# Kernel tuning notes

Hardware: AMD Instinct MI355X
Metric: run time of the kernel (lower is better)

The kernel has to match this reference:

```python
import jax, jax.numpy as jnp
from jax import lax

D_MODEL = 2048
BATCH = 4
SEQ = 4096
DEPTH = 4

GRID_W = 64
CTX_LEN = 256
N_MIXERS = 2
N_RET_LAYERS = (DEPTH + 1) // 2
N_MLA_LAYERS = DEPTH // 2

RET_HEADS = 8
RET_DK = D_MODEL // RET_HEADS
RET_DV = 2 * D_MODEL // RET_HEADS
RET_CHUNK = 128
RET_ROPE_BASE = 10000.0
GN_EPS = 1e-6

MLA_HEADS = 16
MLA_Q_LORA = 512
MLA_KV_LORA = 512
MLA_D_NOPE = 128
MLA_D_ROPE = 64
MLA_D_V = 128
MLA_Q_BLOCK = 128
MLA_SCALE = (MLA_D_NOPE + MLA_D_ROPE) ** -0.5
AXIAL_ROPE_BASE = 10000.0
RMS_EPS = 1e-6

FFN_HIDDEN = (((8 * D_MODEL + 2) // 3) + 255) // 256 * 256

DEEPNORM_ALPHA = (2 * DEPTH) ** 0.25
DEEPNORM_BETA = (8 * DEPTH) ** -0.25
LN_EPS = 1e-5


def layer_norm(x, g, b):
    xf = x.astype(jnp.float32)
    mu = jnp.mean(xf, axis=-1, keepdims=True)
    var = jnp.mean(jnp.square(xf - mu), axis=-1, keepdims=True)
    return ((xf - mu) * lax.rsqrt(var + LN_EPS) * g + b).astype(x.dtype)


def rms_norm(x, g):
    xf = x.astype(jnp.float32)
    return (xf * lax.rsqrt(jnp.mean(jnp.square(xf), axis=-1, keepdims=True) + RMS_EPS) * g).astype(x.dtype)


def rope_tables(pos, inv_freq):
    ang = pos.astype(jnp.float32)[:, None] * inv_freq[None, :]
    return jnp.cos(ang), jnp.sin(ang)


def apply_rope(x, cos, sin):
    x1, x2 = jnp.split(x, 2, axis=-1)
    c = cos[:, None, :]
    s = sin[:, None, :]
    return jnp.concatenate([x1 * c - x2 * s, x1 * s + x2 * c], axis=-1).astype(x.dtype)


def apply_rope_2d(x, row_cos, row_sin, col_cos, col_sin):
    xr, xc = jnp.split(x, 2, axis=-1)
    return jnp.concatenate([apply_rope(xr, row_cos, row_sin), apply_rope(xc, col_cos, col_sin)], axis=-1)


def modulation(cond, w, b):
    return jnp.split(jax.nn.silu(cond) @ w + b, 6, axis=-1)


def retention_chunkwise(q, k, v, log_gamma, s0):
    B, H, N, dk = q.shape
    dv = v.shape[-1]
    C = RET_CHUNK
    nc = N // C

    def to_chunks(t):
        return t.reshape(B, H, nc, C, t.shape[-1]).transpose(2, 0, 1, 3, 4)

    idx = jnp.arange(C, dtype=jnp.float32)
    diff = idx[:, None] - idx[None, :]
    intra = jnp.where(diff >= 0, jnp.exp(log_gamma[:, None, None] * jnp.maximum(diff, 0.0)), 0.0)
    q_dec = jnp.exp(log_gamma[:, None] * (idx + 1.0))[:, :, None]
    k_dec = jnp.exp(log_gamma[:, None] * (C - 1.0 - idx))[:, :, None]
    c_dec = jnp.exp(log_gamma * C)[:, None, None]

    def step(S, qkv):
        qc, kc, vc = qkv
        scores = jnp.einsum('bhid,bhjd->bhij', qc, kc) * intra
        o = jnp.einsum('bhij,bhjv->bhiv', scores, vc) + jnp.einsum('bhid,bhdv->bhiv', qc * q_dec, S)
        S = S * c_dec + jnp.einsum('bhjd,bhjv->bhdv', kc * k_dec, vc)
        return S, o

    S, o = lax.scan(step, s0, (to_chunks(q), to_chunks(k), to_chunks(v)))
    return o.transpose(1, 2, 0, 3, 4).reshape(B, H, N, dv), S


def head_group_norm(o):
    mu = jnp.mean(o, axis=-1, keepdims=True)
    var = jnp.mean(jnp.square(o - mu), axis=-1, keepdims=True)
    o = (o - mu) * lax.rsqrt(var + GN_EPS)
    B, H, N, dv = o.shape
    return o.transpose(0, 2, 1, 3).reshape(B, N, H * dv)


def retention_mixer(u_x, u_c, ret_cos, ret_sin, w_qkv, w_g, decay_logit, w_o, ctx_out):
    H, dk, dv = RET_HEADS, RET_DK, RET_DV

    def project(u):
        B, N, _ = u.shape
        q, k, v = jnp.split(u @ w_qkv, [H * dk, 2 * H * dk], axis=-1)
        return q.reshape(B, N, H, dk), k.reshape(B, N, H, dk) * (dk ** -0.5), v.reshape(B, N, H, dv)

    def heads_first(t):
        return t.astype(jnp.float32).transpose(0, 2, 1, 3)

    q_x, k_x, v_x = project(u_x)
    q_x = apply_rope(q_x, ret_cos, ret_sin)
    k_x = apply_rope(k_x, ret_cos, ret_sin)
    q_x, k_x, v_x = heads_first(q_x), heads_first(k_x), heads_first(v_x)
    q_c, k_c, v_c = project(u_c)
    q_c, k_c, v_c = heads_first(q_c), heads_first(k_c), heads_first(v_c)

    log_gamma = jax.nn.log_sigmoid(decay_logit.astype(jnp.float32))
    s0 = jnp.zeros((q_x.shape[0], H, dk, dv), jnp.float32)
    flip = lambda t: jnp.flip(t, axis=2)
    oc_f, sc_f = retention_chunkwise(q_c, k_c, v_c, log_gamma[0], s0)
    ox_f, _ = retention_chunkwise(q_x, k_x, v_x, log_gamma[0], sc_f)
    oc_b, sc_b = retention_chunkwise(flip(q_c), flip(k_c), flip(v_c), log_gamma[1], s0)
    ox_b, _ = retention_chunkwise(flip(q_x), flip(k_x), flip(v_x), log_gamma[1], sc_b)

    def combine(u, o_f, o_b):
        g_f, g_b = jnp.split(u @ w_g, 2, axis=-1)
        y = (jax.nn.silu(g_f) * head_group_norm(o_f).astype(u.dtype)
             + jax.nn.silu(g_b) * head_group_norm(o_b).astype(u.dtype))
        return y @ w_o

    y_x = combine(u_x, ox_f, flip(ox_b))
    y_c = combine(u_c, oc_f, flip(oc_b)) if ctx_out else None
    return y_x, y_c


def mla_attend(qn, qr, kn, kr, v):
    s = jnp.einsum('bqhd,bkhd->bhqk', qn, kn) + jnp.einsum('bqhd,bkd->bhqk', qr, kr)
    p = jax.nn.softmax(s.astype(jnp.float32) * MLA_SCALE, axis=-1)
    return jnp.einsum('bhqk,bkhd->bqhd', p.astype(v.dtype), v)


def mla_block_attention(qn, qr, kn, kr, v):
    B, N, H, _ = qn.shape
    nb = N // MLA_Q_BLOCK

    def blocks(t):
        return t.reshape(B, nb, MLA_Q_BLOCK, *t.shape[2:]).swapaxes(0, 1)

    o = lax.map(lambda qs: mla_attend(qs[0], qs[1], kn, kr, v), (blocks(qn), blocks(qr)))
    return o.swapaxes(0, 1).reshape(B, N, H, MLA_D_V)


def mla_mixer(u_x, u_c, row_cos, row_sin, col_cos, col_sin,
              w_dq, g_q, w_uq, w_dkv, g_kv, w_ukv, w_o, ctx_out):
    H, dn, dr, dv = MLA_HEADS, MLA_D_NOPE, MLA_D_ROPE, MLA_D_V

    def queries(u):
        B, N, _ = u.shape
        q = (rms_norm(u @ w_dq, g_q) @ w_uq).reshape(B, N, H, dn + dr)
        return q[..., :dn], q[..., dn:]

    def keys_values(u):
        B, N, _ = u.shape
        ckv = u @ w_dkv
        c_kv = rms_norm(ckv[..., :MLA_KV_LORA], g_kv)
        kr = ckv[..., MLA_KV_LORA:]
        kv = (c_kv @ w_ukv).reshape(B, N, H, dn + dv)
        return kv[..., :dn], kr, kv[..., dn:]

    qn_x, qr_x = queries(u_x)
    qr_x = apply_rope_2d(qr_x, row_cos, row_sin, col_cos, col_sin)
    kn_x, kr_x, v_x = keys_values(u_x)
    kr_x = apply_rope_2d(kr_x[:, :, None, :], row_cos, row_sin, col_cos, col_sin)[:, :, 0, :]
    kn_c, kr_c, v_c = keys_values(u_c)

    kn = jnp.concatenate([kn_x, kn_c], axis=1)
    kr = jnp.concatenate([kr_x, kr_c], axis=1)
    v = jnp.concatenate([v_x, v_c], axis=1)
    B, N, _ = u_x.shape
    o_x = mla_block_attention(qn_x, qr_x, kn, kr, v)
    y_x = o_x.reshape(B, N, H * dv) @ w_o
    y_c = None
    if ctx_out:
        qn_c, qr_c = queries(u_c)
        o_c = mla_attend(qn_c, qr_c, kn_c, kr_c, v_c)
        y_c = o_c.reshape(B, u_c.shape[1], H * dv) @ w_o
    return y_x, y_c


def swiglu(u, w_in, w_out):
    a, b = jnp.split(u @ w_in, 2, axis=-1)
    return (jax.nn.silu(a) * b) @ w_out


def setup_inputs(seed: int = 0) -> dict:
    key = jax.random.key(seed)
    ks = jax.random.split(key, 21)
    f32 = jnp.float32
    D, F = D_MODEL, FFN_HIDDEN

    def nrm(k, shape, scale):
        return jax.random.normal(k, shape, f32) * scale

    ret_qkv_w = 2 * RET_HEADS * RET_DK + RET_HEADS * RET_DV
    base_logit = jnp.log(2.0 ** (5.0 + jnp.arange(RET_HEADS, dtype=f32)) - 1.0)
    return {
        'x': nrm(ks[0], (BATCH, SEQ, D), 1.0),
        'c': nrm(ks[1], (BATCH, D), 1.0),
        'ctx': nrm(ks[2], (BATCH, CTX_LEN, D), 1.0),
        'c_ctx': nrm(ks[3], (D,), 1.0),
        'ada_w': nrm(ks[4], (DEPTH, D, 6 * D), 0.5 * D ** -0.5),
        'ada_b': nrm(ks[5], (DEPTH, 6 * D), 0.02),
        'ln_g': 1.0 + nrm(ks[6], (DEPTH, 2, D), 0.02),
        'ln_b': nrm(ks[7], (DEPTH, 2, D), 0.02),
        'ret_w_qkv': nrm(ks[8], (N_RET_LAYERS, D, ret_qkv_w), D ** -0.5),
        'ret_w_g': nrm(ks[9], (N_RET_LAYERS, D, 2 * RET_HEADS * RET_DV), D ** -0.5),
        'ret_decay_logit': base_logit + nrm(ks[10], (N_RET_LAYERS, 2, RET_HEADS), 0.1),
        'ret_w_o': nrm(ks[11], (N_RET_LAYERS, RET_HEADS * RET_DV, D), DEEPNORM_BETA * (RET_HEADS * RET_DV) ** -0.5),
        'mla_w_dq': nrm(ks[12], (N_MLA_LAYERS, D, MLA_Q_LORA), D ** -0.5),
        'mla_g_q': 1.0 + nrm(ks[13], (N_MLA_LAYERS, MLA_Q_LORA), 0.02),
        'mla_w_uq': nrm(ks[14], (N_MLA_LAYERS, MLA_Q_LORA, MLA_HEADS * (MLA_D_NOPE + MLA_D_ROPE)), MLA_Q_LORA ** -0.5),
        'mla_w_dkv': nrm(ks[15], (N_MLA_LAYERS, D, MLA_KV_LORA + MLA_D_ROPE), D ** -0.5),
        'mla_g_kv': 1.0 + nrm(ks[16], (N_MLA_LAYERS, MLA_KV_LORA), 0.02),
        'mla_w_ukv': nrm(ks[17], (N_MLA_LAYERS, MLA_KV_LORA, MLA_HEADS * (MLA_D_NOPE + MLA_D_V)), MLA_KV_LORA ** -0.5),
        'mla_w_o': nrm(ks[18], (N_MLA_LAYERS, MLA_HEADS * MLA_D_V, D), DEEPNORM_BETA * (MLA_HEADS * MLA_D_V) ** -0.5),
        'ffn_w_in': nrm(ks[19], (DEPTH, D, 2 * F), D ** -0.5),
        'ffn_w_out': nrm(ks[20], (DEPTH, F, D), DEEPNORM_BETA * F ** -0.5),
    }


def reference(x, c, ctx, c_ctx, ada_w, ada_b, ln_g, ln_b,
              ret_w_qkv, ret_w_g, ret_decay_logit, ret_w_o,
              mla_w_dq, mla_g_q, mla_w_uq, mla_w_dkv, mla_g_kv, mla_w_ukv, mla_w_o,
              ffn_w_in, ffn_w_out):
    N = x.shape[1]
    ROWS = N // GRID_W
    rows = jnp.repeat(jnp.arange(ROWS), GRID_W)
    cols = jnp.tile(jnp.arange(GRID_W), ROWS)
    t = jnp.arange(N)

    axial_dim = MLA_D_ROPE // 2
    axial_inv = AXIAL_ROPE_BASE ** (-jnp.arange(axial_dim // 2, dtype=jnp.float32) * 2.0 / axial_dim)
    row_cos, row_sin = rope_tables(rows, axial_inv)
    col_cos, col_sin = rope_tables(cols, axial_inv)
    ret_inv = RET_ROPE_BASE ** (-jnp.linspace(0.0, 1.0, RET_DK // 2, dtype=jnp.float32))
    ret_cos, ret_sin = rope_tables(t, ret_inv)

    h_x, h_c = x, ctx
    for i in range(DEPTH):
        ctx_out = i < DEPTH - 1
        sh_a, sc_a, g_a, sh_f, sc_f, g_f = [m[:, None, :] for m in modulation(c, ada_w[i], ada_b[i])]
        csh_a, csc_a, cg_a, csh_f, csc_f, cg_f = modulation(c_ctx, ada_w[i], ada_b[i])

        u_x = h_x * (1.0 + sc_a) + sh_a
        u_c = h_c * (1.0 + csc_a) + csh_a
        j = i // N_MIXERS
        if i % N_MIXERS == 0:
            y_x, y_c = retention_mixer(u_x, u_c, ret_cos, ret_sin, ret_w_qkv[j], ret_w_g[j],
                                       ret_decay_logit[j], ret_w_o[j], ctx_out)
# ... rest of the reference not shown
```

## Files before the change

kernel.hip:

```cpp
#include <hip/hip_runtime.h>
#include <cstdio>
#include <cstdint>
#define MK_LAUNCH_PER_PHASE 0
namespace pg8 {
#define PG8_LAS __attribute__((address_space(3)))
typedef unsigned short bf16_t;
typedef short bf16x8 __attribute__((ext_vector_type(8)));
typedef float f32x4 __attribute__((ext_vector_type(4)));
typedef unsigned u32x4 __attribute__((ext_vector_type(4)));
constexpr int BM = 256, BK = 64, HALF = 128, HTB = HALF * BK * 2  , STAGE_BYTES = 8 * HTB, NXCD = 8, WGM = 8;

__host__ __device__ __forceinline__ int lds_byte(int r, int c) { const int st = (r >> 4) * 2 + (c >> 5), rr = r & 15, cc = c & 31, ob = rr * 64 + cc * 2; return st * 1024 + (ob ^ (((ob >> 9) & 1) << 5)); }
__host__ __device__ __forceinline__ void stage_rc(int b, int& R, int& C) { const int st = b / 1024, sb = b % 1024, swz = sb ^ (((sb >> 9) & 1) << 5); R = (st >> 1) * 16 + swz / 64; C = (st & 1) * 32 + (swz % 64) / 2; }
__host__ __device__ __forceinline__ int perm32(int rho) { const int n = rho >> 4, i = rho & 15; return 8 * (i >> 2) + 4 * n + (i & 3); }

struct Unit { int pm, pn, k0, nt, ks; };
struct Gemm { const bf16_t* A; const bf16_t* Bt; int M, N, K; };

struct StaticOrder {
    int nM, nN, nwg, G, c;
    __host__ __device__ void init(int M, int N, int G_, int c_) { nM = M / BM; nN = N / BM; nwg = nM * nN; G = G_; c = c_; }
    __host__ __device__ bool next(int i, Unit& u) const {
        const long L = (long)i * G + c; if (L >= nwg) return false;
        int wgid = (int)L; { const int q = nwg / NXCD, r = nwg % NXCD, xcd = wgid % NXCD, off = wgid / NXCD; wgid = (xcd < r ? xcd * (q + 1) : r * (q + 1) + (xcd - r) * q) + off; }
// ... 434 lines not shown
};
__device__ __forceinline__ float rms_rstd(const float* p) { const f32x4 a = *(const f32x4*)p, b = *(const f32x4*)(p + 4); return rsqrtf(((a[0] + a[1]) + (a[2] + a[3]) + (b[0] + b[1]) + (b[2] + b[3])) * (1.0f / 512.0f) + RMS_EPS); }
struct EpiUKV {
    static constexpr bool PERM = true, AFTER_DRAIN = false;
    bf16 *KN, *VB; const float* ssq;
    __device__ __forceinline__ void operator()(AccRef acc, const pg8::Unit& u, int wr, int wc, int fr, int fq) const {
        const int row0 = u.pm * 256 + wr * 64 + fr, cw = u.pn * 128 + wc * 32 + 8 * fq;
#pragma unroll
        for (int ai = 0; ai < 2; ++ai)
#pragma unroll
            for (int m = 0; m < 4; ++m) { const int r = row0 + ai * 128 + m * 16; const float rs = rms_rstd(ssq + (size_t)r * 16 + 8);
#pragma unroll
                for (int bj = 0; bj < 2; ++bj) { const f32x4 v0 = acc[ai][bj][m][0] * rs, v1 = acc[ai][bj][m][1] * rs;
                    v4u w; w.x = cvt_pk_bf16(v0[0], v0[1]); w.y = cvt_pk_bf16(v0[2], v0[3]); w.z = cvt_pk_bf16(v1[0], v1[1]); w.w = cvt_pk_bf16(v1[2], v1[3]);
                    *(v4u*)((bj ? VB : KN) + (size_t)r * 2048 + cw) = w; } }
    }
};
struct EpiUQ {
    static constexpr bool PERM = true, AFTER_DRAIN = false;
    bf16* QB; const float* acs; const float* ssq;
    __device__ __forceinline__ void operator()(AccRef acc, const pg8::Unit& u, int wr, int wc, int fr, int fq) const {
        const int row0 = u.pm * 256 + wr * 64 + fr, tj = u.pm % 17; const bool isctx = (tj == 16); const int t0 = tj * 256 + wr * 64 + fr;
#pragma unroll
        for (int bj = 0; bj < 2; ++bj) { const int blk = 4 * u.pn + 2 * bj + (wc >> 1); const bool rope = ((blk % 3) == 2) && !isctx;
            const int col = u.pn * 256 + bj * 128 + wc * 32 + 8 * fq, p0 = 16 * (wc & 1) + 4 * fq;
#pragma unroll
            for (int ai = 0; ai < 2; ++ai)
#pragma unroll
                for (int m = 0; m < 4; ++m) { const int r = row0 + ai * 128 + m * 16, t = t0 + ai * 128 + m * 16; const float rs = rms_rstd(ssq + (size_t)r * 16);
                    f32x4 v0 = acc[ai][bj][m][0] * rs, v1 = acc[ai][bj][m][1] * rs;
                    if (rope) { const f32x4* cp = (const f32x4*)(acs + ((size_t)t * 32 + p0) * 2); const f32x4 c0 = cp[0], c1 = cp[1];
                        v0 = (f32x4){v0[0] * c0[0] - v0[1] * c0[1], v0[0] * c0[1] + v0[1] * c0[0], v0[2] * c0[2] - v0[3] * c0[3], v0[2] * c0[3] + v0[3] * c0[2]};
                        v1 = (f32x4){v1[0] * c1[0] - v1[1] * c1[1], v1[0] * c1[1] + v1[1] * c1[0], v1[2] * c1[2] - v1[3] * c1[3], v1[2] * c1[3] + v1[3] * c1[2]}; }
                    v4u w; w.x = cvt_pk_bf16(v0[0], v0[1]); w.y = cvt_pk_bf16(v0[2], v0[3]); w.z = cvt_pk_bf16(v1[0], v1[1]); w.w = cvt_pk_bf16(v1[2], v1[3]);
                    *(v4u*)(QB + (size_t)r * 3072 + col) = w; } }
    }
};

__device__ __forceinline__ int srccol(int mode, int n, int halfn) {
    if (mode == 1) { if (n >= 4096) return n; const int d = n & 255; return (n & ~255) + ((d & 1) ? 128 + (d >> 1) : (d >> 1)); }
    if (mode == 2) { const int t = n >> 8, r = n & 255; return (r < 128) ? t * 128 + r : halfn + t * 128 + (r - 128); }
    if (mode == 4) { const int h = n / 192, d = n - h * 192; if (d < 128) return n; const int p = d - 128, hf = p >> 5, dd = p & 31; return h * 192 + 128 + hf * 32 + ((dd & 1) ? 16 + (dd >> 1) : (dd >> 1)); }
    if (mode == 5) { const int hf = n >> 5, dd = n & 31; return 512 + hf * 32 + ((dd & 1) ? 16 + (dd >> 1) : (dd >> 1)); }
    return n;
}
struct CvtJob { const float* W; bf16* WT; int ldw, K, Nd, mode, halfn; const float* kscale; };
template <bool KS> __device__ __forceinline__ void transpose_item(const CvtJob& J, LAS float* scr, int item, int lane) {
    const int nblk = J.Nd / 32, kb = item / nblk, nb = item - kb * nblk, k0 = 64 * kb, n0 = 32 * nb;
    const int sc = srccol(J.mode, n0 + (lane & 31), J.halfn);
#pragma unroll
    for (int i = 0; i < 32; ++i) { const int kk = 2 * i + (lane >> 5); float w = J.W[(size_t)(k0 + kk) * J.ldw + sc]; if (KS) w *= J.kscale[k0 + kk]; scr[kk * 33 + (lane & 31)] = w; }
    LDS_WAIT(); asm volatile("" ::: "memory");
    const int c = lane & 7;
#pragma unroll
    for (int j = 0; j < 4; ++j) { const int n = (lane >> 3) + 8 * j; const LAS float* s = scr + (8 * c) * 33 + n;
        v4u o; o.x = cvt_pk_bf16(s[0 * 33], s[1 * 33]); o.y = cvt_pk_bf16(s[2 * 33], s[3 * 33]); o.z = cvt_pk_bf16(s[4 * 33], s[5 * 33]); o.w = cvt_pk_bf16(s[6 * 33], s[7 * 33]);
        *(v4u*)(J.WT + (size_t)(n0 + n) * J.K + k0 + 8 * c) = o; }
    LDS_WAIT(); asm volatile("" ::: "memory");
}

struct Args { const float* in[21]; float* out; unsigned char* ws; int ph_lo, ph_hi; };
enum { I_X = 0, I_C, I_CTX, I_CCTX, I_ADAW, I_ADAB, I_LNG, I_LNB, I_RWQKV, I_RWG, I_RDEC, I_RWO, I_MWDQ, I_MGQ, I_MWUQ, I_MWDKV, I_MGKV, I_MWUKV, I_MWO, I_FWIN, I_FWOUT };

__device__ __forceinline__ CvtJob cvt_job(const Args& a, int j) {
    unsigned char* ws = a.ws; CvtJob J; J.mode = 0; J.halfn = 0; J.kscale = nullptr;
    if (j < 6) { const int l = j / 3, k = j - 3 * l;
        if (k == 0) { J.W = a.in[I_RWQKV] + (size_t)l * 2048 * 8192; J.WT = (bf16*)(ws + WS_WQKV) + (size_t)l * 8192 * 2048; J.ldw = 8192; J.K = 2048; J.Nd = 8192; J.mode = 1; }
        else if (k == 1) { J.W = a.in[I_RWG] + (size_t)l * 2048 * 8192; J.WT = (bf16*)(ws + WS_WG) + (size_t)l * 8192 * 2048; J.ldw = 8192; J.K = 2048; J.Nd = 8192; J.mode = 2; J.halfn = 4096; }
        else { J.W = a.in[I_RWO] + (size_t)l * 4096 * 2048; J.WT = (bf16*)(ws + WS_WOR) + (size_t)l * 2048 * 4096; J.ldw = 2048; J.K = 4096; J.Nd = 2048; }
    } else if (j < 18) { const int jj = j - 6, l = jj / 6, k = jj - 6 * l; bf16* wd = (bf16*)(ws + WS_WD) + (size_t)l * 1280 * 2048;
        if (k == 0) { J.W = a.in[I_MWDQ] + (size_t)l * 2048 * 512; J.WT = wd; J.ldw = 512; J.K = 2048; J.Nd = 512; }
        else if (k == 1) { J.W = a.in[I_MWDKV] + (size_t)l * 2048 * 576; J.WT = wd + (size_t)512 * 2048; J.ldw = 576; J.K = 2048; J.Nd = 512; }
        else if (k == 2) { J.W = a.in[I_MWDKV] + (size_t)l * 2048 * 576; J.WT = wd + (size_t)1024 * 2048; J.ldw = 576; J.K = 2048; J.Nd = 64; J.mode = 5; }
        else if (k == 3) { J.W = a.in[I_MWUQ] + (size_t)l * 512 * 3072; J.WT = (bf16*)(ws + WS_WUQ) + (size_t)l * 3072 * 512; J.ldw = 3072; J.K = 512; J.Nd = 3072; J.mode = 4; J.kscale = a.in[I_MGQ] + (size_t)l * 512; }
        else if (k == 4) { J.W = a.in[I_MWUKV] + (size_t)l * 512 * 4096; J.WT = (bf16*)(ws + WS_WUKV) + (size_t)l * 4096 * 512; J.ldw = 4096; J.K = 512; J.Nd = 4096; J.kscale = a.in[I_MGKV] + (size_t)l * 512; }
        else { J.W = a.in[I_MWO] + (size_t)l * 2048 * 2048; J.WT = (bf16*)(ws + WS_WOM) + (size_t)l * 2048 * 2048; J.ldw = 2048; J.K = 2048; J.Nd = 2048; }
    } else { const int jj = j - 18, l = jj >> 1;
        if ((jj & 1) == 0) { J.W = a.in[I_FWIN] + (size_t)l * 2048 * 11264; J.WT = (bf16*)(ws + WS_WIN) + (size_t)l * 11264 * 2048; J.ldw = 11264; J.K = 2048; J.Nd = 11264; J.mode = 2; J.halfn = 5632; }
        else { J.W = a.in[I_FWOUT] + (size_t)l * 5632 * 2048; J.WT = (bf16*)(ws + WS_WOUT) + (size_t)l * 2048 * 5632; J.ldw = 2048; J.K = 5632; J.Nd = 2048; }
    }
    return J;
}
constexpr int N_CVT_JOBS = 26;

__device__ __forceinline__ void phase_pro_a(const Args& a, LAS unsigned char* lds, int tid, int lane, int wave, int vcu, int G) {
    unsigned char* ws = a.ws;
    const int gw = vcu * NWAVES + wave, NGW = G * NWAVES;
#ifndef PROA_REP_CVT
#define PROA_REP_CVT 1
#endif
#ifndef PROA_REP_GEMV
#define PROA_REP_GEMV 1
#endif
    for (int rep_c = 0; rep_c < PROA_REP_CVT; ++rep_c)
    { LAS float* scr = (LAS float*)(lds + wave * 16384);
      int cum = 0;
      for (int j = 0; j < N_CVT_JOBS; ++j) { const CvtJob J = cvt_job(a, j); const int nit = (J.K / 64) * (J.Nd / 32);
          int start = (gw - cum) % NGW; if (start < 0) start += NGW;
          if (J.kscale) { for (int it = start; it < nit; it += NGW) transpose_item<true>(J, scr, it, lane); }
          else { for (int it = start; it < nit; it += NGW) transpose_item<false>(J, scr, it, lane); }
          cum = (cum + nit) % NGW; }
      const int gt = vcu * 512 + tid, NT = G * 512;
      for (int l = 0; l < 2; ++l) { v4u* z = (v4u*)((bf16*)(ws + WS_WD) + (size_t)l * 1280 * 2048 + (size_t)1088 * 2048);
          for (int i = gt; i < 192 * 2048 / 8; i += NT) z[i] = (v4u){0u, 0u, 0u, 0u}; }
    }
    __syncthreads();
    { const int gt = vcu * 512 + tid, NT = G * 512; f32x2* rcs = (f32x2*)(ws + WS_RCS); f32x2* acs = (f32x2*)(ws + WS_ACS);
      for (int e = gt; e < 4096 * 128; e += NT) { const int t = e >> 7, j = e & 127; const float inv = exp2f(-((float)j * (1.0f / 127.0f)) * 13.287712379549449f);
          const float ang = (float)t * inv; rcs[e] = (f32x2){cosf(ang), sinf(ang)}; }
      for (int e = gt; e < 4096 * 32; e += NT) { const int t = e >> 5, p = e & 31; const int j = p & 15; const float inv = exp2f(-((float)j * (1.0f / 16.0f)) * 13.287712379549449f);
          const float pos = (p < 16) ? (float)(t >> 6) : (float)(t & 63); const float ang = pos * inv; acs[e] = (f32x2){cosf(ang), sinf(ang)}; }
    }
    { LAS float* sc = (LAS float*)lds;
      LAS float* red = (LAS float*)(lds + 5 * 2048 * 4);
      for (int i = tid; i < 5 * 2048; i += 512) { const float v = (i < 4 * 2048) ? a.in[I_C][i] : a.in[I_CCTX][i - 4 * 2048]; sc[i] = silu_f(v); }
      __syncthreads();
      float* mod = (float*)(ws + WS_MOD);
      const int kq = lane >> 4, c4 = lane & 15;
      for (int rep_g = 0; rep_g < PROA_REP_GEMV; ++rep_g)
      for (int it = vcu; it < 4 * 192; it += G) { const int layer = it / 192, col0 = (it - layer * 192) * 64;
          const float* Wl = a.in[I_ADAW] + (size_t)layer * 2048 * 12288 + col0 + 4 * c4;
          float acc[5][4];
#pragma unroll
          for (int r = 0; r < 5; ++r)
#pragma unroll
              for (int e = 0; e < 4; ++e) acc[r][e] = 0.f;
#pragma unroll 8
          for (int j = 0; j < 64; ++j) { const int k = wave * 256 + 4 * j + kq; const f32x4 w = *(const f32x4*)(Wl + (size_t)k * 12288);
#pragma unroll
              for (int r = 0; r < 5; ++r) { const float s = sc[r * 2048 + k]; acc[r][0] += s * w[0]; acc[r][1] += s * w[1]; acc[r][2] += s * w[2]; acc[r][3] += s * w[3]; } }
#pragma unroll
          for (int r = 0; r < 5; ++r)
#pragma unroll
              for (int e = 0; e < 4; ++e) { float v = acc[r][e]; v += shx(v, 16, lane); v += shx(v, 32, lane); acc[r][e] = v; }
          if (lane < 16) {
#pragma unroll
              for (int r = 0; r < 5; ++r)
#pragma unroll
                  for (int e = 0; e < 4; ++e) red[(wave * 5 + r) * 64 + 4 * c4 + e] = acc[r][e]; }
          __syncthreads();
          if (tid < 320) { const int r = tid >> 6, c = tid & 63; float s = 0.f;
#pragma unroll
              for (int w = 0; w < 8; ++w) s += red[(w * 5 + r) * 64 + c];
              mod[((size_t)layer * 5 + r) * 12288 + col0 + c] = s + a.in[I_ADAB][(size_t)layer * 12288 + col0 + c]; }
          __syncthreads(); }
    }
}

__device__ __forceinline__ const float* src_row(const Args& a, int r, int& r5) {
    const int b = r / TPB, t = r - b * TPB;
    if (t < SEQ) { r5 = b; return a.in[I_X] + ((size_t)b * SEQ + t) * D; }
    r5 = 4; return a.in[I_CTX] + ((size_t)b * CTXL + (t - SEQ)) * D;
}
__device__ __forceinline__ void phase_pro_b(const Args& a, int lane, int wave, int vcu, int G) {
    const int gw = vcu * NWAVES + wave, NGW = G * NWAVES; const float* mod = (const float*)(a.ws + WS_MOD);
    bf16* U = (bf16*)(a.ws + WS_U);
    for (int r = gw; r < M; r += NGW) { int r5; const float* src = src_row(a, r, r5); const float* sh = mod + (size_t)r5 * 12288, *scl = sh + 2048;
#pragma unroll
        for (int j = 0; j < 8; ++j) { const int c = 4 * lane + 256 * j; const f32x4 v = *(const f32x4*)(src + c), s = *(const f32x4*)(scl + c), t = *(const f32x4*)(sh + c);
            const f32x4 uu = v * (1.0f + s) + t;
            v2u w; w.x = cvt_pk_bf16(uu[0], uu[1]); w.y = cvt_pk_bf16(uu[2], uu[3]); *(v2u*)(U + (size_t)r * D + c) = w; } }
}
template <bool FIRST> __device__ __forceinline__ void phase_ln_t(const Args& a, int layer, int which, LAS unsigned char* lds, int tid, int lane, int wave, int vcu, int G, bool dry) {
    const float* mod = (const float*)(a.ws + WS_MOD);
    const h16* H = (const h16*)(a.ws + WS_H); h16* Hw = (h16*)(a.ws + (dry ? WS_END : WS_H)); bf16* U = (bf16*)(a.ws + (dry ? WS_END + 136 * MiB : WS_U)); const bf16* Y = (const bf16*)(a.ws + WS_Y);
    const bool latonly = (layer == DEPTH - 1), final = (layer == DEPTH - 1) && which == 1; const bool ysplit = !latonly; const float* YP = (const float*)(a.ws + WS_YP);
    const float* lg = a.in[I_LNG] + ((size_t)layer * 2 + which) * D; const float* lb = a.in[I_LNB] + ((size_t)layer * 2 + which) * D;
    const int gch = which ? 5 : 2; const int nlayer = final ? 0 : (which ? layer + 1 : layer), nsh = which ? 0 : 3;
    const int nrows = latonly ? BATCH * SEQ : M, rpc = nrows / G;
    LAS float* V = (LAS float*)lds;
    if (G != 256) return;
    const int bb = vcu >> 6, c6 = vcu & 63; const int i0 = 0;
    __syncthreads();
    {
        const int i4 = 4 * tid; f32x4 v8[8];
#pragma unroll
        for (int v = 0; v < 2; ++v) { const int r5 = v ? 4 : bb;
            v8[v * 3 + 0] = *(const f32x4*)(mod + ((size_t)layer * 5 + r5) * 12288 + gch * 2048 + i4);
            v8[v * 3 + 1] = *(const f32x4*)(mod + ((size_t)nlayer * 5 + r5) * 12288 + nsh * 2048 + i4);
            v8[v * 3 + 2] = *(const f32x4*)(mod + ((size_t)nlayer * 5 + r5) * 12288 + (nsh + 1) * 2048 + i4); }
// ... 364 lines not shown
  f32x16 pA0, pA1, pB0, pB1; float mnA, mnB, alA, alB; bf16x8 pa0, pa1, pa2, pa3; const int NT = seq / KVBLK;
  SLOAD(0); VM_WAIT(); SWRITE(0); __syncthreads();
  qkt(pA0, pA1, K_lds, R_lds, qr, r32, hi); partialSM(pA0, pA1, m_reg, mnA, alA);
  SLOAD(KVBLK);
  VM_WAIT(); SWRITE(1); __syncthreads();
  for (int j = 1; j + 1 < NT; j += 2) {
    SBAR(); qkt(pB0, pB1, K_lds + SHM_K, R_lds + SHM_R, qr, r32, hi);
    finishSM(pA0, pA1, alA, l_reg, pa0, pa1, pa2, pa3); SBAR();
    SLOAD((j + 1) * KVBLK); SBAR();
    pv_d0(o, vb0, pa0, pa1, pa2, pa3); partialSM(pB0, pB1, m_reg, mnB, alB);
    __syncthreads(); VM_WAIT(); SWRITE(0);
    RESC(alB); __syncthreads();
    SBAR(); qkt(pA0, pA1, K_lds, R_lds, qr, r32, hi);
    finishSM(pB0, pB1, alB, l_reg, pa0, pa1, pa2, pa3); SBAR();
    SLOAD((j + 2) * KVBLK); SBAR();
    pv_d0(o, vb0 + SHM_V, pa0, pa1, pa2, pa3); partialSM(pA0, pA1, m_reg, mnA, alA);
    __syncthreads(); VM_WAIT(); SWRITE(1);
    RESC(alA); __syncthreads();
  }
  SBAR(); qkt(pB0, pB1, K_lds + SHM_K, R_lds + SHM_R, qr, r32, hi);
  finishSM(pA0, pA1, alA, l_reg, pa0, pa1, pa2, pa3); SBAR();
  pv_d0(o, vb0, pa0, pa1, pa2, pa3); partialSM(pB0, pB1, m_reg, mnB, alB);
  __syncthreads(); RESC(alB);
  finishSM(pB0, pB1, alB, l_reg, pa0, pa1, pa2, pa3); SBAR();
  pv_d0(o, vb0 + SHM_V, pa0, pa1, pa2, pa3);
  if (hi == 0) li_l[r32] = l_reg; asm volatile("s_waitcnt lgkmcnt(0)" ::: "memory");
  float rli[16];
#pragma unroll
  for (int r = 0; r < 16; ++r) rli[r] = __builtin_amdgcn_rcpf(li_l[crow(r, hi)]);
  bf16* Ow = Ob + (size_t)(wid * QBLK) * LDO;
#pragma unroll
  for (int r = 0; r < 16; ++r) { const int orow = crow(r, hi);
#pragma unroll
    for (int d0 = 0; d0 < 4; ++d0) Ow[(size_t)orow * LDO + d0 * 32 + r32] = (bf16)(cvt_pk_bf16(o[d0][r] * rli[r], 0.f) & 0xffffu); }
  __syncthreads();
#undef SLOAD
#undef SWRITE
#undef RESC
}
}

__device__ __forceinline__ void phase_attn(const Args& a, bool withctx, LAS unsigned char* lds, int tid, int vcu, int G) {
    const bf16* QB = (const bf16*)(a.ws + WS_QB); const bf16* KN = (const bf16*)(a.ws + WS_KN); const bf16* KR = (const bf16*)(a.ws + WS_KR); const bf16* VB = (const bf16*)(a.ws + WS_VB);
    bf16* AO = (bf16*)(a.ws + WS_AO);
    const int nunits = 1024 + (withctx ? 64 : 0);
    for (int u = vcu; u < nunits; u += G) {
        int b, h, qrow0, krow0, seq;
        if (u < 1024) { const int bh = u >> 4, qb = u & 15; b = bh >> 4; h = bh & 15; qrow0 = b * TPB + qb * 256; krow0 = b * TPB; seq = TPB; }
        else { const int v = u - 1024; b = v >> 4; h = v & 15; qrow0 = b * TPB + SEQ; krow0 = b * TPB + SEQ; seq = CTXL; }
        att::attn_body(QB + (size_t)qrow0 * 3072 + h * 192, KN + (size_t)krow0 * 2048 + h * 128, KR + (size_t)krow0 * 64, VB + (size_t)krow0 * 2048 + h * 128,
                       AO + (size_t)qrow0 * 2048 + h * 128, seq, lds, tid);
    }
}

constexpr int PH_PER_LAYER = 10, PH_TOTAL = 2 + DEPTH * PH_PER_LAYER;
#ifndef MK_LAUNCH_PER_PHASE
#define MK_LAUNCH_PER_PHASE 0
#endif

__global__ void __launch_bounds__(NWAVES * 64, 2) fwd(Args a) {
    extern __shared__ __attribute__((aligned(16))) unsigned char lds_raw[];
    LAS unsigned char* lds = (LAS unsigned char*)lds_raw;
    const int tid = threadIdx.x, lane = tid & 63, wave = __builtin_amdgcn_readfirstlane(tid >> 6);
    const int G = gridDim.x; const int bx = blockIdx.x; const int vcu = (G % 8 == 0) ? (bx % 8) * (G / 8) + bx / 8 : bx;
    volatile LAS unsigned* MISC = (volatile LAS unsigned*)(lds + MISC_OFF);
    for (int u = tid; u < (LDS_BYTES - LDSCTL_OFF) / 4; u += NWAVES * 64) ((LAS unsigned*)(lds + LDSCTL_OFF))[u] = 0u;
    __syncthreads();
    const int lo = a.ph_lo, hi = a.ph_hi; const bool use_bar = (hi - lo) > 1;
    XcdBarrier bar; bar.bar = (unsigned*)(a.ws + WS_CTL) + CW_BAR; bar.x = 0; bar.st = MISC + 8;
    if (use_bar) bar = xcd_barrier_post((unsigned*)(a.ws + WS_CTL) + CW_BAR, MISC + 8);
#ifndef DBLMASK
#define DBLMASK 0u
#endif
#define REP(k) (((DBLMASK >> (k)) & 1) ? 2 : 1)
#ifndef PHMASK
#define PHMASK 0xFFFFFFFFu
#endif
#define IN(k) (lo <= (k) && (k) < hi)
#define SEAM(k) do { if ((k) + 1 < hi) xcd_barrier(bar, wave); } while (0)
#define U ((const bf16*)(ws + WS_U))
#define Y ((bf16*)(ws + WS_Y))
#define FRESH_TID() int lane_l; asm volatile("v_mbcnt_lo_u32_b32 %0, -1, 0\n\tv_mbcnt_hi_u32_b32 %0, -1, %0" : "=v"(lane_l));     const int wave_l = wave, tid_l = (wave << 6) | lane_l; (void)tid_l; (void)wave_l; size_t wz_ = 0; asm volatile("" : "+s"(wz_)); Args al = a; al.ws = a.ws + wz_; unsigned char* ws = al.ws; (void)ws;     int bxl = bx, vcul = vcu; asm volatile("" : "+s"(bxl), "+s"(vcul)); (void)bxl; (void)vcul

    if (((PHMASK >> 0) & 1) && IN(0)) { for (int rep = 0; rep < REP(0); ++rep) { FRESH_TID(); phase_pro_a(al, lds, tid_l, lane_l, wave_l, vcul, G); __syncthreads(); } SEAM(0); }
    if (((PHMASK >> 1) & 1) && IN(1)) { FRESH_TID(); phase_pro_b(al, lane_l, wave_l, vcul, G); SEAM(1); }

    for (int layer = 0; layer < DEPTH; ++layer) {
        const int pb = 2 + layer * PH_PER_LAYER; const int j = layer >> 1; const bool last = (layer == DEPTH - 1);
        if ((layer & 1) == 0) {
            if (((PHMASK >> 2) & 1) && IN(pb + 0)) { FRESH_TID();
                pg8::Gemm g{U, (const bf16*)(ws + WS_WQKV) + (size_t)j * 8192 * 2048, M, 8192, 2048}; pg8::TileOrder S; S.init(NTM, 32, G, bxl, 0, 0, 32);
                EpiQKV E{(bf16*)(ws + WS_RQ), (bf16*)(ws + WS_RK), (bf16*)(ws + WS_RV), (const float*)(ws + WS_RCS)};
                for (int rep = 0; rep < REP(2); ++rep) { pg8::gemm_phase<EpiQKV, pg8::TileOrder, true, true>(lds, g, S, E, tid_l); __syncthreads(); } SEAM(pb + 0); }
            if (((PHMASK >> 3) & 1) && IN(pb + 1)) { for (int rep = 0; rep < REP(3); ++rep) { FRESH_TID(); phase_ret_scan(al, j, lds, tid_l, lane_l, wave_l, vcul, G); __syncthreads(); } SEAM(pb + 1); }
            if (((PHMASK >> 4) & 1) && IN(pb + 2)) { FRESH_TID();
                pg8::Gemm g{U, (const bf16*)(ws + WS_WG) + (size_t)j * 8192 * 2048, M, 8192, 2048}; pg8::TileOrder S; S.init(NTM, 32, G, bxl, 0, 0, 32);
                EpiGate E{(const bf16*)(ws + WS_OF), (const bf16*)(ws + WS_OB), (const float*)(ws + WS_PART), (bf16*)(ws + WS_YG)};
                for (int rep = 0; rep < REP(4); ++rep) { pg8::gemm_phase<EpiGate, pg8::TileOrder, true, true>(lds, g, S, E, tid_l); __syncthreads(); } SEAM(pb + 2); }
            if (((PHMASK >> 5) & 1) && IN(pb + 3)) { FRESH_TID();
                pg8::Gemm g{(const bf16*)(ws + WS_YG), (const bf16*)(ws + WS_WOR) + (size_t)j * 2048 * 4096, M, 2048, 4096}; pg8::TileOrder S; S.init(NTL, 8, G, bxl, 1, KSPLIT, 64);
                EpiBf E{Y, Y, 2048, 0, (float*)(ws + WS_YP)};
                for (int rep = 0; rep < REP(5); ++rep) { pg8::gemm_phase<EpiBf, pg8::TileOrder, true, true>(lds, g, S, E, tid_l); __syncthreads(); } SEAM(pb + 3); }
        } else {
            if (((PHMASK >> 6) & 1) && IN(pb + 0)) { FRESH_TID();
                pg8::Gemm g{U, (const bf16*)(ws + WS_WD) + (size_t)j * 1280 * 2048, M, 1280, 2048}; pg8::TileOrder S; S.init(NTM, 5, G, bxl, 0, 0, 32);
                EpiDQKV E{(bf16*)(ws + WS_CQN), (bf16*)(ws + WS_CKVN), (bf16*)(ws + WS_KR), (float*)(ws + WS_SSQ), (const float*)(ws + WS_ACS)};
                for (int rep = 0; rep < REP(6); ++rep) { pg8::gemm_phase<EpiDQKV, pg8::TileOrder, true, true>(lds, g, S, E, tid_l); __syncthreads(); } SEAM(pb + 0); }
            if (((PHMASK >> 8) & 1) && IN(pb + 2)) { FRESH_TID();
                { pg8::Gemm g{(const bf16*)(ws + WS_CQN), (const bf16*)(ws + WS_WUQ) + (size_t)j * 3072 * 512, M, 3072, 512}; pg8::TileOrder S; S.init(last ? NTL : NTM, 12, G, bxl, last ? 1 : 0, 0, 8);
                  EpiUQ E{(bf16*)(ws + WS_QB), (const float*)(ws + WS_ACS), (const float*)(ws + WS_SSQ)};
                  for (int rep = 0; rep < REP(8); ++rep) { pg8::gemm_phase<EpiUQ, pg8::TileOrder, true, true>(lds, g, S, E, tid_l); __syncthreads(); } }
                __syncthreads();
                { pg8::Gemm g{(const bf16*)(ws + WS_CKVN), (const bf16*)(ws + WS_WUKV) + (size_t)j * 4096 * 512, M, 4096, 512}; pg8::TileOrder S; S.init(NTM, 16, G, bxl, 0, 0, 8);
                  EpiUKV E{(bf16*)(ws + WS_KN), (bf16*)(ws + WS_VB), (const float*)(ws + WS_SSQ)};
                  for (int rep = 0; rep < REP(8); ++rep) { pg8::gemm_phase<EpiUKV, pg8::TileOrder, true, true>(lds, g, S, E, tid_l); __syncthreads(); } }
                SEAM(pb + 2); }
            if (((PHMASK >> 9) & 1) && IN(pb + 3)) { FRESH_TID(); for (int rep = 0; rep < REP(9); ++rep) phase_attn(al, !last, lds, tid_l, vcul, G); SEAM(pb + 3); }
            if (((PHMASK >> 10) & 1) && IN(pb + 4)) { FRESH_TID();
                pg8::Gemm g{(const bf16*)(ws + WS_AO), (const bf16*)(ws + WS_WOM) + (size_t)j * 2048 * 2048, M, 2048, 2048}; pg8::TileOrder S; S.init(NTL, 8, G, bxl, 1, last ? 0 : KSPLIT, 32);
                EpiBf E{Y, Y, 2048, 0, (float*)(ws + WS_YP)};
                for (int rep = 0; rep < REP(10); ++rep) { pg8::gemm_phase<EpiBf, pg8::TileOrder, true, true>(lds, g, S, E, tid_l); __syncthreads(); } SEAM(pb + 4); }
        }
        if (((PHMASK >> 11) & 1) && IN(pb + 5)) { if (REP(11) > 1) { FRESH_TID(); phase_ln(al, layer, 0, lds, tid_l, lane_l, wave_l, vcul, G, true); } FRESH_TID(); phase_ln(al, layer, 0, lds, tid_l, lane_l, wave_l, vcul, G); SEAM(pb + 5); }
        if (((PHMASK >> 12) & 1) && IN(pb + 6)) { FRESH_TID();
            pg8::Gemm g{U, (const bf16*)(ws + WS_WIN) + (size_t)layer * 11264 * 2048, M, 11264, 2048}; pg8::TileOrder S; S.init(last ? NTL : NTM, 44, G, bxl, last ? 1 : 0, 0, 32);
            EpiSwiglu E{(bf16*)(ws + WS_HID)};
#if defined(SPLIT_WIN_PROBE)
            { pg8::TileOrder S1 = S; S1.ilim = 6; pg8::gemm_phase<EpiSwiglu, pg8::TileOrder, true, true>(lds, g, S1, E, tid_l); __syncthreads(); xcd_barrier(bar, wave);
              pg8::TileOrder S2 = S; S2.ioff = 6; pg8::gemm_phase<EpiSwiglu, pg8::TileOrder, true, true>(lds, g, S2, E, tid_l); __syncthreads(); } SEAM(pb + 6); }
#else
            for (int rep = 0; rep < REP(12); ++rep) { pg8::gemm_phase<EpiSwiglu, pg8::TileOrder, true, true>(lds, g, S, E, tid_l); __syncthreads(); } SEAM(pb + 6); }
#endif
        if (((PHMASK >> 13) & 1) && IN(pb + 7)) { FRESH_TID();
            pg8::Gemm g{(const bf16*)(ws + WS_HID), (const bf16*)(ws + WS_WOUT) + (size_t)layer * 2048 * 5632, M, 2048, 5632}; pg8::TileOrder S; S.init(NTL, 8, G, bxl, 1, last ? 0 : KSPLIT, 88);
            EpiBf E{Y, Y, 2048, 0, (float*)(ws + WS_YP)};
            for (int rep = 0; rep < REP(13); ++rep) { pg8::gemm_phase<EpiBf, pg8::TileOrder, true, true>(lds, g, S, E, tid_l); __syncthreads(); } SEAM(pb + 7); }
        if (((PHMASK >> 14) & 1) && IN(pb + 8)) { if (REP(11) > 1) { FRESH_TID(); phase_ln(al, layer, 1, lds, tid_l, lane_l, wave_l, vcul, G, true); } FRESH_TID(); phase_ln(al, layer, 1, lds, tid_l, lane_l, wave_l, vcul, G); SEAM(pb + 8); }
    }
#undef IN
#undef SEAM
#undef U
#undef Y
}

extern "C" void kernel_launch(void* const* d_in, const int* in_sizes, int n_in, void* d_out, int out_size, void* d_ws, size_t ws_size, hipStream_t stream) {
    static int grid = 0;
    if (grid == 0) {
        if (n_in != 21 || ws_size < WS_END) { fprintf(stderr, "kernel_launch: need 21 inputs and %zu bytes of workspace; got %d, %zu\n", (size_t)WS_END, n_in, ws_size); grid = -1; return; }
        int dev = 0, cus = 0, per_cu = 0;
        if (hipGetDevice(&dev) != hipSuccess || hipDeviceGetAttribute(&cus, hipDeviceAttributeMultiprocessorCount, dev) != hipSuccess) { grid = -1; return; }
        if (hipFuncSetAttribute((const void*)fwd, hipFuncAttributeMaxDynamicSharedMemorySize, LDS_BYTES) != hipSuccess) { fprintf(stderr, "kernel_launch: hipFuncSetAttribute failed\n"); grid = -1; return; }
        if (hipOccupancyMaxActiveBlocksPerMultiprocessor(&per_cu, (const void*)fwd, NWAVES * 64, LDS_BYTES) != hipSuccess || per_cu < 1)
            fprintf(stderr, "kernel_launch: occupancy query reports %d workgroups per CU\n", per_cu);
        (void)hipGetLastError();
        grid = cus;
    }
    if (grid < 0) return;
    if (hipMemsetAsync((char*)d_ws + WS_CTL, 0, CTL_ZERO_BYTES, stream) != hipSuccess) return;
    Args a{};
    for (int i = 0; i < 21; ++i) a.in[i] = (const float*)d_in[i];
    a.out = (float*)d_out; a.ws = (unsigned char*)d_ws;
#if MK_LAUNCH_PER_PHASE
    for (int p = 0; p < PH_TOTAL; ++p) {
        const int pl = (p - 2) % PH_PER_LAYER, layer = (p - 2) / PH_PER_LAYER;
        if (p >= 2 && (pl == 9 || (pl == 4 && (layer & 1) == 0))) continue;
        a.ph_lo = p; a.ph_hi = p + 1;
        hipLaunchKernelGGL(fwd, dim3(grid), dim3(NWAVES * 64), LDS_BYTES, stream, a);
    }
#else
    a.ph_lo = 0; a.ph_hi = PH_TOTAL;
    hipLaunchKernelGGL(fwd, dim3(grid), dim3(NWAVES * 64), LDS_BYTES, stream, a);
#endif
    const hipError_t le = hipPeekAtLastError();
    if (le != hipSuccess) fprintf(stderr, "kernel_launch: launch failed: %s\n", hipGetErrorName(le));
}
```

Before: 10.36 ms.

## Defer later-layer weight transposes into idle workgroups of early GEMM tails

Moves the bf16 transpose/convert jobs for weights used only by later layers out of the prologue. They now run in the tail of earlier GEMM phases, on the workgroups that have no tiles (bx beyond the tile count), and any leftovers are finished before layer 1's final LN. The aim is to shorten the serial prologue by filling idle CUs during under-occupied GEMM phases. This adds indexing logic that only applies when the grid is 256, and it risks slowing phases where those workgroups would otherwise reach the barrier early.

```diff
diff --git a/kernel.hip b/kernel.hip
--- a/kernel.hip
+++ b/kernel.hip
@@ -540,7 +540,40 @@
     return J;
 }
 constexpr int N_CVT_JOBS = 26;
-
+__host__ __device__ constexpr bool cvt_deferred(int j) { return (j >= 3 && j < 6) || (j >= 12 && j < 18) || (j >= 22); }
+constexpr int N_DEF_ITEMS = 2 * 8192 + 4096 + (512 + 512 + 64 + 768 + 1024 + 2048) + 2 * (11264 + 5632);
+
+__device__ __forceinline__ bool def_resolve(const Args& a, int idx, CvtJob& J, int& it) {
+    if (idx >= N_DEF_ITEMS) return false;
+    int cum = 0;
+    for (int j = 0; j < N_CVT_JOBS; ++j) { if (!cvt_deferred(j)) continue; const CvtJob Jj = cvt_job(a, j); const int nit = (Jj.K / 64) * (Jj.Nd / 32);
+        if (idx < cum + nit) { J = Jj; it = idx - cum; return true; }
+        cum += nit; }
+    return false;
+}
+__device__ __forceinline__ void convert_deferred(const Args& a, LAS float* scr, int lane, int first, int stride, int cnt) {
+    for (int k0 = 0; k0 < cnt; k0 += 4) {
+        CvtJob J[4]; int it[4]; bool ok[4]; float r[4][32];
+#pragma unroll
+        for (int q = 0; q < 4; ++q) { ok[q] = def_resolve(a, first + (k0 + q) * stride, J[q], it[q]);
+            if (ok[q]) { const int nblk = J[q].Nd / 32, kb = it[q] / nblk, nb = it[q] - kb * nblk, kk0 = 64 * kb, n0 = 32 * nb; const int sc = srccol(J[q].mode, n0 + (lane & 31), J[q].halfn);
+                const float* wp = J[q].W + (size_t)(kk0 + (lane >> 5)) * J[q].ldw + sc;
+#pragma unroll
+                for (int i = 0; i < 32; ++i) r[q][i] = wp[(size_t)(2 * i) * J[q].ldw]; } }
+#pragma unroll
+        for (int q = 0; q < 4; ++q) { if (!ok[q]) continue;
+            const int nblk = J[q].Nd / 32, kb = it[q] / nblk, nb = it[q] - kb * nblk, kk0 = 64 * kb, n0 = 32 * nb;
+#pragma unroll
+            for (int i = 0; i < 32; ++i) { const int kk = 2 * i + (lane >> 5); float w = r[q][i]; if (J[q].kscale) w *= J[q].kscale[kk0 + kk]; scr[kk * 33 + (lane & 31)] = w; }
+            LDS_WAIT(); asm volatile("" ::: "memory");
+            const int c = lane & 7;
+#pragma unroll
+            for (int j = 0; j < 4; ++j) { const int n = (lane >> 3) + 8 * j; const LAS float* s = scr + (8 * c) * 33 + n;
+                v4u o; o.x = cvt_pk_bf16(s[0 * 33], s[1 * 33]); o.y = cvt_pk_bf16(s[2 * 33], s[3 * 33]); o.z = cvt_pk_bf16(s[4 * 33], s[5 * 33]); o.w = cvt_pk_bf16(s[6 * 33], s[7 * 33]);
+                *(v4u*)(J[q].WT + (size_t)(n0 + n) * J[q].K + kk0 + 8 * c) = o; }
+            LDS_WAIT(); asm volatile("" ::: "memory"); }
+    }
+}
 __device__ __forceinline__ void phase_pro_a(const Args& a, LAS unsigned char* lds, int tid, int lane, int wave, int vcu, int G) {
     unsigned char* ws = a.ws;
     const int gw = vcu * NWAVES + wave, NGW = G * NWAVES;
@@ -553,7 +586,7 @@
     for (int rep_c = 0; rep_c < PROA_REP_CVT; ++rep_c)
     { LAS float* scr = (LAS float*)(lds + wave * 16384);
       int cum = 0;
-      for (int j = 0; j < N_CVT_JOBS; ++j) { const CvtJob J = cvt_job(a, j); const int nit = (J.K / 64) * (J.Nd / 32);
+      for (int j = 0; j < N_CVT_JOBS; ++j) { if (cvt_deferred(j)) continue; const CvtJob J = cvt_job(a, j); const int nit = (J.K / 64) * (J.Nd / 32);
           int start = (gw - cum) % NGW; if (start < 0) start += NGW;
           if (J.kscale) { for (int it = start; it < nit; it += NGW) transpose_item<true>(J, scr, it, lane); }
           else { for (int it = start; it < nit; it += NGW) transpose_item<false>(J, scr, it, lane); }
@@ -1084,6 +1117,9 @@
 #define Y ((bf16*)(ws + WS_Y))
 #define FRESH_TID() int lane_l; asm volatile("v_mbcnt_lo_u32_b32 %0, -1, 0\n\tv_mbcnt_hi_u32_b32 %0, -1, %0" : "=v"(lane_l));     const int wave_l = wave, tid_l = (wave << 6) | lane_l; (void)tid_l; (void)wave_l; size_t wz_ = 0; asm volatile("" : "+s"(wz_)); Args al = a; al.ws = a.ws + wz_; unsigned char* ws = al.ws; (void)ws;     int bxl = bx, vcul = vcu; asm volatile("" : "+s"(bxl), "+s"(vcul)); (void)bxl; (void)vcul
 
+#define TAIL(cur_, fi_, cnt_) do { if (G == 256 && bxl >= (fi_)) convert_deferred(al, (LAS float*)(lds + wave_l * 16384), lane_l, (cur_) + (bxl - (fi_)) * NWAVES + wave_l, (G - (fi_)) * NWAVES, (cnt_)); } while (0)
+    constexpr int TS_QKV = 0, TS_GATE = TS_QKV + 128 * 8 * 8, TS_WIN0 = TS_GATE + 128 * 8 * 8, TS_WOUT0 = TS_WIN0 + 80 * 8 * 12, TS_DQKV = TS_WOUT0 + 128 * 8 * 8, TS_WIN1 = TS_DQKV + 172 * 8 * 12, TS_WOUT1 = TS_WIN1 + 80 * 8 * 12, TS_END = TS_WOUT1 + 128 * 8 * 8;
+
     if (((PHMASK >> 0) & 1) && IN(0)) { for (int rep = 0; rep < REP(0); ++rep) { FRESH_TID(); phase_pro_a(al, lds, tid_l, lane_l, wave_l, vcul, G); __syncthreads(); } SEAM(0); }
     if (((PHMASK >> 1) & 1) && IN(1)) { FRESH_TID(); phase_pro_b(al, lane_l, wave_l, vcul, G); SEAM(1); }
 
@@ -1093,12 +1129,12 @@
             if (((PHMASK >> 2) & 1) && IN(pb + 0)) { FRESH_TID();
                 pg8::Gemm g{U, (const bf16*)(ws + WS_WQKV) + (size_t)j * 8192 * 2048, M, 8192, 2048}; pg8::TileOrder S; S.init(NTM, 32, G, bxl, 0, 0, 32);
                 EpiQKV E{(bf16*)(ws + WS_RQ), (bf16*)(ws + WS_RK), (bf16*)(ws + WS_RV), (const float*)(ws + WS_RCS)};
-                for (int rep = 0; rep < REP(2); ++rep) { pg8::gemm_phase<EpiQKV, pg8::TileOrder, true, true>(lds, g, S, E, tid_l); __syncthreads(); } SEAM(pb + 0); }
+                for (int rep = 0; rep < REP(2); ++rep) { pg8::gemm_phase<EpiQKV, pg8::TileOrder, true, true>(lds, g, S, E, tid_l); __syncthreads(); } if (layer == 0) TAIL(TS_QKV, 128, 8); SEAM(pb + 0); }
             if (((PHMASK >> 3) & 1) && IN(pb + 1)) { for (int rep = 0; rep < REP(3); ++rep) { FRESH_TID(); phase_ret_scan(al, j, lds, tid_l, lane_l, wave_l, vcul, G); __syncthreads(); } SEAM(pb + 1); }
             if (((PHMASK >> 4) & 1) && IN(pb + 2)) { FRESH_TID();
                 pg8::Gemm g{U, (const bf16*)(ws + WS_WG) + (size_t)j * 8192 * 2048, M, 8192, 2048}; pg8::TileOrder S; S.init(NTM, 32, G, bxl, 0, 0, 32);
                 EpiGate E{(const bf16*)(ws + WS_OF), (const bf16*)(ws + WS_OB), (const float*)(ws + WS_PART), (bf16*)(ws + WS_YG)};
-                for (int rep = 0; rep < REP(4); ++rep) { pg8::gemm_phase<EpiGate, pg8::TileOrder, true, true>(lds, g, S, E, tid_l); __syncthreads(); } SEAM(pb + 2); }
+                for (int rep = 0; rep < REP(4); ++rep) { pg8::gemm_phase<EpiGate, pg8::TileOrder, true, true>(lds, g, S, E, tid_l); __syncthreads(); } if (layer == 0) TAIL(TS_GATE, 128, 8); SEAM(pb + 2); }
             if (((PHMASK >> 5) & 1) && IN(pb + 3)) { FRESH_TID();
                 pg8::Gemm g{(const bf16*)(ws + WS_YG), (const bf16*)(ws + WS_WOR) + (size_t)j * 2048 * 4096, M, 2048, 4096}; pg8::TileOrder S; S.init(NTL, 8, G, bxl, 1, KSPLIT, 64);
                 EpiBf E{Y, Y, 2048, 0, (float*)(ws + WS_YP)};
@@ -1107,7 +1143,7 @@
             if (((PHMASK >> 6) & 1) && IN(pb + 0)) { FRESH_TID();
                 pg8::Gemm g{U, (const bf16*)(ws + WS_WD) + (size_t)j * 1280 * 2048, M, 1280, 2048}; pg8::TileOrder S; S.init(NTM, 5, G, bxl, 0, 0, 32);
                 EpiDQKV E{(bf16*)(ws + WS_CQN), (bf16*)(ws + WS_CKVN), (bf16*)(ws + WS_KR), (float*)(ws + WS_SSQ), (const float*)(ws + WS_ACS)};
-                for (int rep = 0; rep < REP(6); ++rep) { pg8::gemm_phase<EpiDQKV, pg8::TileOrder, true, true>(lds, g, S, E, tid_l); __syncthreads(); } SEAM(pb + 0); }
+                for (int rep = 0; rep < REP(6); ++rep) { pg8::gemm_phase<EpiDQKV, pg8::TileOrder, true, true>(lds, g, S, E, tid_l); __syncthreads(); } if (layer == 1) TAIL(TS_DQKV, 84, 12); SEAM(pb + 0); }
             if (((PHMASK >> 8) & 1) && IN(pb + 2)) { FRESH_TID();
                 { pg8::Gemm g{(const bf16*)(ws + WS_CQN), (const bf16*)(ws + WS_WUQ) + (size_t)j * 3072 * 512, M, 3072, 512}; pg8::TileOrder S; S.init(last ? NTL : NTM, 12, G, bxl, last ? 1 : 0, 0, 8);
                   EpiUQ E{(bf16*)(ws + WS_QB), (const float*)(ws + WS_ACS), (const float*)(ws + WS_SSQ)};
@@ -1131,12 +1167,14 @@
             { pg8::TileOrder S1 = S; S1.ilim = 6; pg8::gemm_phase<EpiSwiglu, pg8::TileOrder, true, true>(lds, g, S1, E, tid_l); __syncthreads(); xcd_barrier(bar, wave);
               pg8::TileOrder S2 = S; S2.ioff = 6; pg8::gemm_phase<EpiSwiglu, pg8::TileOrder, true, true>(lds, g, S2, E, tid_l); __syncthreads(); } SEAM(pb + 6); }
 #else
-            for (int rep = 0; rep < REP(12); ++rep) { pg8::gemm_phase<EpiSwiglu, pg8::TileOrder, true, true>(lds, g, S, E, tid_l); __syncthreads(); } SEAM(pb + 6); }
+            for (int rep = 0; rep < REP(12); ++rep) { pg8::gemm_phase<EpiSwiglu, pg8::TileOrder, true, true>(lds, g, S, E, tid_l); __syncthreads(); } if (layer < 2) TAIL(layer == 0 ? TS_WIN0 : TS_WIN1, 176, 12); SEAM(pb + 6); }
 #endif
         if (((PHMASK >> 13) & 1) && IN(pb + 7)) { FRESH_TID();
             pg8::Gemm g{(const bf16*)(ws + WS_HID), (const bf16*)(ws + WS_WOUT) + (size_t)layer * 2048 * 5632, M, 2048, 5632}; pg8::TileOrder S; S.init(NTL, 8, G, bxl, 1, last ? 0 : KSPLIT, 88);
             EpiBf E{Y, Y, 2048, 0, (float*)(ws + WS_YP)};
-            for (int rep = 0; rep < REP(13); ++rep) { pg8::gemm_phase<EpiBf, pg8::TileOrder, true, true>(lds, g, S, E, tid_l); __syncthreads(); } SEAM(pb + 7); }
+            for (int rep = 0; rep < REP(13); ++rep) { pg8::gemm_phase<EpiBf, pg8::TileOrder, true, true>(lds, g, S, E, tid_l); __syncthreads(); } if (layer < 2) TAIL(layer == 0 ? TS_WOUT0 : TS_WOUT1, 128, 8); SEAM(pb + 7); }
+        if (((PHMASK >> 14) & 1) && IN(pb + 8) && layer == 1) { FRESH_TID();
+            const int c0 = (G == 256) ? TS_END : 0; if (c0 < N_DEF_ITEMS) { const int NGW = G * NWAVES; convert_deferred(al, (LAS float*)(lds + wave_l * 16384), lane_l, c0 + vcul * NWAVES + wave_l, NGW, ((N_DEF_ITEMS - c0 + NGW - 1) / NGW + 3) & ~3); } __syncthreads(); }
         if (((PHMASK >> 14) & 1) && IN(pb + 8)) { if (REP(11) > 1) { FRESH_TID(); phase_ln(al, layer, 1, lds, tid_l, lane_l, wave_l, vcul, G, true); } FRESH_TID(); phase_ln(al, layer, 1, lds, tid_l, lane_l, wave_l, vcul, G); SEAM(pb + 8); }
     }
 #undef IN
```

Result: no change. 10.33 ms (-0.3%).
